# Kernel optimization log

Hardware: AMD Instinct MI355X
Metric: run time of the kernel (lower is better)

Reference implementation:

```python
"""Two-layer hybrid decoder trunk.

Each layer has three pre-RMSNorm residual sub-layers:
  1. parallel head-group token mixer (Hymba-style): one combined input projection whose
     columns are partitioned among three mixers, all reading the same normalised input:
       A) stick-breaking attention (8 heads x 64, strictly causal, no positional encoding)
       B) chunked spatial-gating MLP (gMLP SGU, 4 channel groups x 64, causal 128x128 per chunk)
       C) gated linear attention (GLA, 4 heads, dk=32, dv=64, low-rank data-dependent gate)
     the three group outputs are concatenated (512+256+256 = 1024) into one output projection.
  2. cross-attention (4 heads) into 256 fixed memory tokens.
  3. PEER product-key expert retrieval FFN (16384 single-neuron experts, 8 heads, top-16).
A final RMSNorm is applied to the residual stream.

Inputs : x (BATCH, SEQ, D_MODEL) float32, mem (BATCH, 256, D_MODEL) float32, per-layer
         parameters stacked on a leading DEPTH axis.
Output : (BATCH, SEQ, D_MODEL)
"""
import jax, jax.numpy as jnp
from jax import lax
import numpy as np

D_MODEL = 1024
BATCH = 16
SEQ = 2048
DEPTH = 2

N_MEM = 256
EPS = 1e-6

SB_HEADS = 8
SB_HEAD_DIM = 64
SB_WIDTH = SB_HEADS * SB_HEAD_DIM
SB_BLOCK = 128
SG_GROUPS = 4
SG_GROUP_DIM = 64
SG_WIDTH = SG_GROUPS * SG_GROUP_DIM
SG_CHUNK = 128
GLA_HEADS = 4
GLA_DK = 32
GLA_DV = 64
GLA_KEY_WIDTH = GLA_HEADS * GLA_DK
GLA_WIDTH = GLA_HEADS * GLA_DV
GLA_GATE_RANK = 16
GLA_TAU = 16.0
GLA_CHUNK = 128

MIX_WIDTH = SB_WIDTH + SG_WIDTH + GLA_WIDTH
IN_SPLITS = [SB_WIDTH, SB_WIDTH, SB_WIDTH,
             SG_WIDTH, SG_WIDTH,
             GLA_KEY_WIDTH, GLA_KEY_WIDTH,
             GLA_WIDTH, GLA_WIDTH,
             GLA_GATE_RANK]
IN_WIDTH = sum(IN_SPLITS)

X_HEADS = 4
X_HEAD_DIM = D_MODEL // X_HEADS

PEER_HEADS = 8
PEER_KEYS = 128
PEER_N = PEER_KEYS * PEER_KEYS
PEER_DQ = 128
PEER_TOPK = 16
PEER_TOKENS = 128


def rmsnorm(x, gain):
    xf = x.astype(jnp.float32)
    y = xf * lax.rsqrt(jnp.mean(xf * xf, axis=-1, keepdims=True) + EPS)
    return (y * gain.astype(jnp.float32)).astype(x.dtype)


def stick_breaking_attention(q, k, v):
    S = q.shape[2]
    scale = SB_HEAD_DIM ** -0.5
    outs = []
    for start in range(0, S, SB_BLOCK):
        end = start + SB_BLOCK
        kb, vb = k[:, :, :end], v[:, :, :end]
        z = jnp.einsum('bhtd,bhsd->bhts', q[:, :, start:end], kb).astype(jnp.float32) * scale
        t_pos = start + jnp.arange(SB_BLOCK)[:, None]
        s_pos = jnp.arange(end)[None, :]
        mask = s_pos < t_pos
        log_not = jnp.where(mask, jax.nn.log_sigmoid(-z), 0.0)
        later = lax.cumsum(log_not, axis=3, reverse=True) - log_not
        w = jnp.where(mask, jnp.exp(jax.nn.log_sigmoid(z) + later), 0.0)
        outs.append(jnp.einsum('bhts,bhsd->bhtd', w.astype(vb.dtype), vb))
    return jnp.concatenate(outs, axis=2)


def spatial_gating(u, v, v_gain, w_s, b_s):
    B, S, _ = u.shape
    u = jax.nn.gelu(u)
    v = rmsnorm(jax.nn.gelu(v), v_gain)
    v = v.reshape(B, S // SG_CHUNK, SG_CHUNK, SG_GROUPS, SG_GROUP_DIM)
    causal = jnp.tril(jnp.ones((SG_CHUNK, SG_CHUNK), dtype=bool))
    w = jnp.where(causal, w_s, jnp.zeros_like(w_s))
    mixed = jnp.einsum('gts,bcsgd->bctgd', w, v) + b_s.T[:, :, None]
    return u * mixed.reshape(B, S, SG_WIDTH)


def gated_linear_attention(q, k, v, log_a):
    B, H, S, dk = q.shape
    dv = v.shape[-1]
    n = S // GLA_CHUNK

    def chunks(t):
        t = t.astype(jnp.float32).reshape(B, H, n, GLA_CHUNK, t.shape[-1])
        return jnp.moveaxis(t, 2, 0)

    qc = chunks(q) * dk ** -0.5
    kc, vc, gc = chunks(k), chunks(v), chunks(log_a)
    causal = jnp.tril(jnp.ones((GLA_CHUNK, GLA_CHUNK), dtype=bool))[:, :, None]

    def step(state, inp):
        qi, ki, vi, gi = inp
        b = jnp.cumsum(gi, axis=2)
        o_inter = jnp.einsum('bhtk,bhkv->bhtv', qi * jnp.exp(b), state)
        diff = b[:, :, :, None, :] - b[:, :, None, :, :]
        decay = jnp.exp(jnp.where(causal, diff, -jnp.inf))
        scores = jnp.einsum('bhtk,bhsk,bhtsk->bhts', qi, ki, decay)
        o_intra = jnp.einsum('bhts,bhsv->bhtv', scores, vi)
        b_end = b[:, :, -1:, :]
        state = (jnp.exp(b_end[:, :, 0, :, None]) * state
                 + jnp.einsum('bhsk,bhsv->bhkv', ki * jnp.exp(b_end - b), vi))
        return state, o_inter + o_intra

    state0 = jnp.zeros((B, H, dk, dv), jnp.float32)
    _, o = lax.scan(step, state0, (qc, kc, vc, gc))
    o = jnp.moveaxis(o, 0, 2).reshape(B, H, S, dv)
    return o.astype(v.dtype)


def hybrid_mixer(h, w_in, sg_v_gain, sg_w_spatial, sg_b_spatial,
                 gla_w_gate, gla_b_gate, gla_out_gain, w_out):
    B, S, _ = h.shape
    proj = h @ w_in
    offsets = np.cumsum(IN_SPLITS)[:-1].tolist()
    sb_q, sb_k, sb_v, sg_u, sg_v, g_q, g_k, g_v, g_o, g_a = jnp.split(proj, offsets, axis=-1)

    def heads(t, n_heads):
        return t.reshape(B, S, n_heads, -1).transpose(0, 2, 1, 3)

    y_sb = stick_breaking_attention(heads(sb_q, SB_HEADS), heads(sb_k, SB_HEADS), heads(sb_v, SB_HEADS))
    y_sb = y_sb.transpose(0, 2, 1, 3).reshape(B, S, SB_WIDTH)

    y_sg = spatial_gating(sg_u, sg_v, sg_v_gain, sg_w_spatial, sg_b_spatial)

    log_a = jax.nn.log_sigmoid((g_a @ gla_w_gate + gla_b_gate).astype(jnp.float32)) / GLA_TAU
    y_gla = gated_linear_attention(heads(g_q, GLA_HEADS), heads(g_k, GLA_HEADS),
                                   heads(g_v, GLA_HEADS), heads(log_a, GLA_HEADS))
    y_gla = y_gla.transpose(0, 2, 1, 3)
    y_gla = rmsnorm(y_gla, gla_out_gain.reshape(GLA_HEADS, GLA_DV)).reshape(B, S, GLA_WIDTH)
    y_gla = y_gla * jax.nn.silu(g_o)

    return jnp.concatenate([y_sb, y_sg, y_gla], axis=-1) @ w_out


def memory_cross_attention(h, mem, mem_gain, w_q, w_kv, w_o):
    B, S, D = h.shape
    m = rmsnorm(mem, mem_gain)
    q = (h @ w_q).reshape(B, S, X_HEADS, X_HEAD_DIM)
    k, v = jnp.split(m @ w_kv, 2, axis=-1)
    k = k.reshape(B, -1, X_HEADS, X_HEAD_DIM)
    v = v.reshape(B, -1, X_HEADS, X_HEAD_DIM)
    s = jnp.einsum('bthd,bmhd->bhtm', q, k).astype(jnp.float32) * X_HEAD_DIM ** -0.5
    p = jax.nn.softmax(s, axis=-1).astype(v.dtype)
    o = jnp.einsum('bhtm,bmhd->bthd', p, v).reshape(B, S, D)
    return o @ w_o


def peer_ffn(h, w_q, sub_keys, expert_u, expert_v):
    B, S, D = h.shape
    tokens = h.reshape(-1, PEER_TOKENS, D)

    def block(xt):
        T = xt.shape[0]
        q = (xt @ w_q).reshape(T, PEER_HEADS, 2, PEER_DQ // 2)
        scores = jnp.einsum('thpd,hpnd->thpn', q, sub_keys).astype(jnp.float32)
        s_top, i_top = lax.top_k(scores, PEER_TOPK)
        cand = s_top[:, :, 0, :, None] + s_top[:, :, 1, None, :]
        cand_idx = i_top[:, :, 0, :, None] * PEER_KEYS + i_top[:, :, 1, None, :]
        c_s, c_i = lax.top_k(cand.reshape(T, PEER_HEADS, -1), PEER_TOPK)
        idx = jnp.take_along_axis(cand_idx.reshape(T, PEER_HEADS, -1), c_i, axis=-1)
        g = jax.nn.softmax(c_s, axis=-1).astype(xt.dtype)
        act = jax.nn.gelu(jnp.einsum('td,thkd->thk', xt, expert_u[idx]))
        return jnp.einsum('thk,thkd->td', g * act, expert_v[idx])

    return lax.map(block, tokens).reshape(B, S, D)


def setup_inputs(seed: int = 0) -> dict:
    key = jax.random.key(seed)
    ks = jax.random.split(key, 22)
    L, D = DEPTH, D_MODEL

    def nrm(k, shape, scale):
        return jax.random.normal(k, shape, jnp.float32) * scale

    def gain(k, shape):
        return 1.0 + 0.05 * jax.random.normal(k, shape, jnp.float32)

    return {
        'x': nrm(ks[0], (BATCH, SEQ, D), 1.0),
        'mem': nrm(ks[1], (BATCH, N_MEM, D), 1.0),
        'norm_mix': gain(ks[2], (L, D)),
        'w_in': nrm(ks[3], (L, D, IN_WIDTH), D ** -0.5),
        'sg_v_gain': gain(ks[4], (L, SG_WIDTH)),
        'sg_w_spatial': nrm(ks[5], (L, SG_GROUPS, SG_CHUNK, SG_CHUNK), SG_CHUNK ** -0.5),
        'sg_b_spatial': gain(ks[6], (L, SG_GROUPS, SG_CHUNK)),
        'gla_w_gate': nrm(ks[7], (L, GLA_GATE_RANK, GLA_KEY_WIDTH), GLA_GATE_RANK ** -0.5),
        'gla_b_gate': gain(ks[8], (L, GLA_KEY_WIDTH)),
        'gla_out_gain': gain(ks[9], (L, GLA_WIDTH)),
        'w_out': nrm(ks[10], (L, MIX_WIDTH, D), MIX_WIDTH ** -0.5),
        'norm_mem': gain(ks[11], (L, D)),
        'mem_gain': gain(ks[12], (L, D)),
        'w_cq': nrm(ks[13], (L, D, D), D ** -0.5),
        'w_ckv': nrm(ks[14], (L, D, 2 * D), D ** -0.5),
        'w_co': nrm(ks[15], (L, D, D), D ** -0.5),
        'norm_ffn': gain(ks[16], (L, D)),
        'peer_w_q': nrm(ks[17], (L, D, PEER_HEADS * PEER_DQ), D ** -0.5),
        'peer_sub_keys': nrm(ks[18], (L, PEER_HEADS, 2, PEER_KEYS, PEER_DQ // 2), (PEER_DQ // 2) ** -0.5),
        'peer_u': nrm(ks[19], (L, PEER_N, D), D ** -0.5),
        'peer_v': nrm(ks[20], (L, PEER_N, D), (PEER_HEADS * PEER_TOPK) ** -0.5),
        'final_gain': gain(ks[21], (D,)),
    }


def reference(x, mem, norm_mix, w_in, sg_v_gain, sg_w_spatial, sg_b_spatial,
              gla_w_gate, gla_b_gate, gla_out_gain, w_out, norm_mem, mem_gain,
              w_cq, w_ckv, w_co, norm_ffn, peer_w_q, peer_sub_keys, peer_u, peer_v,
              final_gain):
    for l in range(DEPTH):
        h = rmsnorm(x, norm_mix[l])
        x = x + hybrid_mixer(h, w_in[l], sg_v_gain[l], sg_w_spatial[l], sg_b_spatial[l],
                             gla_w_gate[l], gla_b_gate[l], gla_out_gain[l], w_out[l])
        h = rmsnorm(x, norm_mem[l])
        x = x + memory_cross_attention(h, mem, mem_gain[l], w_cq[l], w_ckv[l], w_co[l])
        h = rmsnorm(x, norm_ffn[l])
        x = x + peer_ffn(h, peer_w_q[l], peer_sub_keys[l], peer_u[l], peer_v[l])
    return rmsnorm(x, final_gain)
```

## Files before the change

kernel.hip:

```cpp
#include <hip/hip_runtime.h>
#include <hip/hip_cooperative_groups.h>
#include <cstdio>
#include <cstdint>
#include <cmath>
namespace cg = cooperative_groups;

#ifndef PHMASK
#define PHMASK 0xFFFF
#endif
#define EN(n) (((PHMASK) >> (n)) & 1)
#ifndef PROBE_REP_K
#define PROBE_REP_K (-2)
#endif
#ifndef MK_ONE_LAUNCH
#define MK_ONE_LAUNCH 1
#endif

#define LAS __attribute__((address_space(3)))
typedef unsigned short bf16_t;
typedef short bf16x8 __attribute__((ext_vector_type(8)));
typedef short s16x4 __attribute__((ext_vector_type(4)));
typedef short v4i16_t __attribute__((ext_vector_type(4)));
typedef float f32x4 __attribute__((ext_vector_type(4)));
typedef float f32x2 __attribute__((ext_vector_type(2)));
// ... 721 lines not shown
        LDS_SYNC();
        f32x16 o;
#pragma unroll
        for (int r = 0; r < 16; ++r) o[r] = 0.f;
        bf16x8 qf[2];
#pragma unroll
        for (int ks = 0; ks < 2; ++ks) qf[ks] = *(LAS const bf16x8*)(L + GL_QT + (tb * 32 + r32) * GQ_PITCH + (16 * ks + 8 * hh) * 2);
        for (int sb = 0; sb <= tb; ++sb) {
            f32x16 sT;
#pragma unroll
            for (int r = 0; r < 16; ++r) sT[r] = 0.f;
#pragma unroll
            for (int ks = 0; ks < 2; ++ks) { const bf16x8 kf = *(LAS const bf16x8*)(L + GL_KT + (sb * 32 + r32) * GQ_PITCH + (16 * ks + 8 * hh) * 2); sT = MFMA32(kf, qf[ks], sT); }
            if (sb == tb) {
#pragma unroll
                for (int r = 0; r < 16; ++r) if (crow(r, hh) > r32) sT[r] = 0.f;
            }
            const bf16x8 p0 = pack8(sT[0], sT[1], sT[2], sT[3], sT[4], sT[5], sT[6], sT[7]), p1 = pack8(sT[8], sT[9], sT[10], sT[11], sT[12], sT[13], sT[14], sT[15]);
#pragma unroll
            for (int s = 0; s < 2; ++s) {
                const LAS char* vb = L + GL_VV + (sb * 32 + 16 * s + 4 * hh + tq) * GV_PITCH + (dh * 32 + blk * 16) * 2 + tp * 8;
                const bf16x8 a = cat8(vtr(vb), vtr(vb + 8 * GV_PITCH));
                o = MFMA32(a, s == 0 ? p0 : p1, o);
            }
        }
#pragma unroll
        for (int ks = 0; ks < 2; ++ks) {
            const bf16x8 a = *(LAS const bf16x8*)(L + GL_ST + (dh * 32 + r32) * GS_PITCH + (16 * ks + 8 * hh) * 2);
            o = MFMA32(a, qf[ks], o);
        }
        if (tb == 0) {
#pragma unroll
            for (int ks = 0; ks < 8; ++ks) {
                const LAS char* kb = L + GL_KT + (16 * ks + 8 * hh + tq) * GQ_PITCH + (blk * 16) * 2 + tp * 8;
                const bf16x8 a = cat8(vtr(kb), vtr(kb + 4 * GQ_PITCH));
                const LAS char* vb = L + GL_VV + (16 * ks + 8 * hh + tq) * GV_PITCH + (dh * 32 + blk * 16) * 2 + tp * 8;
                const bf16x8 bfr = cat8(vtr(vb), vtr(vb + 4 * GV_PITCH));
                st = MFMA32(a, bfr, st);
            }
#pragma unroll
            for (int r = 0; r < 16; ++r) st[r] *= Dd[crow(r, hh)];
        }
        float ssq = 0.f;
#pragma unroll
        for (int r = 0; r < 16; ++r) ssq += o[r] * o[r];
        ssq += __shfl_xor(ssq, 32);
        if (hh == 0) SSQ[(tb * 32 + r32) * 2 + dh] = ssq;
        LDS_SYNC();
        {
            const int t = tb * 32 + r32; const float tot = SSQ[t * 2] + SSQ[t * 2 + 1]; const float rstd = 1.0f / sqrtf(tot * (1.0f / 64.0f) + EPS);
            const float* gn = INP(I_GLA_OG) + l * 256 + h * 64 + dh * 32 + 4 * hh;
            bf16_t* yo = YCAT + (m0 + t) * 1024 + 768 + h * 64 + dh * 32 + 4 * hh;
#pragma unroll
            for (int g = 0; g < 4; ++g) {
                const u32x2 gw = gov[g]; const f32x4 gg = *(const f32x4*)(gn + 8 * g);
                const float y0 = o[4 * g] * rstd * gg[0] * silu(bflo(gw.x)), y1 = o[4 * g + 1] * rstd * gg[1] * silu(bfhi(gw.x));
                const float y2 = o[4 * g + 2] * rstd * gg[2] * silu(bflo(gw.y)), y3 = o[4 * g + 3] * rstd * gg[3] * silu(bfhi(gw.y));
                u32x2 wv; wv.x = cvtpk(y0, y1); wv.y = cvtpk(y2, y3); *(u32x2*)(yo + 8 * g) = wv;
            }
        }
        if (tb == 0) {
#pragma unroll
            for (int g = 0; g < 4; ++g) { u32x2 wv; wv.x = cvtpk(st[4 * g], st[4 * g + 1]); wv.y = cvtpk(st[4 * g + 2], st[4 * g + 3]);
                *(LAS u32x2*)(L + GL_ST + (dh * 32 + r32) * GS_PITCH + (8 * g + 4 * hh) * 2) = wv; }
        }
        LDS_SYNC();
    }
#undef GC_LOAD
}

constexpr int XA_PITCH = 528;
template <int PITCH, int I0, int N> DI void xattn_load(const bf16_t* src, int tid, u32x4 (&v)[N]) {
    const bf16_t* p = src + (size_t)(tid >> 5) * PITCH + (tid & 31) * 8;
#pragma unroll
    for (int i = 0; i < N; ++i) v[i] = *(const u32x4*)(p + (size_t)(I0 + i) * 16 * PITCH);
}
template <int I0, int N> DI void xattn_store(LAS char* img, int tid, const u32x4 (&v)[N]) {
    LAS char* d = img + (tid >> 5) * XA_PITCH + (tid & 31) * 16;
#pragma unroll
    for (int i = 0; i < N; ++i) *(LAS u32x4*)(d + (I0 + i) * 16 * XA_PITCH) = v[i];
}
DI void xattn_unit(const Frame& F, const bf16_t* CQ, const bf16_t* Kl, const bf16_t* VTl, bf16_t* O, int pm, int h) {
    LAS char* img = (LAS char*)F.lds;
    const int lane = F.lane, r32 = lane & 31, hh = lane >> 5, b = pm >> 3;
    const size_t tok = (size_t)pm * 256 + F.wave * 32 + r32;
    { u32x4 sk[16]; xattn_load<1024, 0, 16>(Kl + (size_t)b * 256 * 1024 + h * 256, F.tid, sk); xattn_store<0, 16>(img, F.tid, sk); }
    const bf16_t* qrow = CQ + tok * 1024 + h * 256 + 8 * hh;
    bf16x8 qn = *(const bf16x8*)qrow;
    LDS_SYNC();
    u32x4 sv0[8]; xattn_load<256, 0, 8>(VTl + (size_t)(b * 4 + h) * 256 * 256, F.tid, sv0);
    f32x16 acc[8];
#pragma unroll
    for (int kb = 0; kb < 8; ++kb)
#pragma unroll
        for (int r = 0; r < 16; ++r) acc[kb][r] = 0.f;
#pragma unroll 1
    for (int ks = 0; ks < 16; ++ks) {
        const bf16x8 q = qn;
        qn = *(const bf16x8*)(qrow + 16 * (ks < 15 ? ks + 1 : ks));
        const LAS char* kp = img + r32 * XA_PITCH + (16 * ks + 8 * hh) * 2;
#pragma unroll
        for (int kb = 0; kb < 8; ++kb) acc[kb] = MFMA32(*(LAS const bf16x8*)(kp + kb * 32 * XA_PITCH), q, acc[kb]);
    }
    float mx = -INFINITY;
#pragma unroll
    for (int kb = 0; kb < 8; ++kb)
#pragma unroll
        for (int r = 0; r < 16; ++r) mx = fmaxf(mx, acc[kb][r]);
    mx = fmaxf(mx, __shfl_xor(mx, 32));
    float sum = 0.f;
#pragma unroll
    for (int kb = 0; kb < 8; ++kb)
#pragma unroll
        for (int r = 0; r < 16; ++r) { const float p = fexp2(acc[kb][r] - mx); acc[kb][r] = p; sum += p; }
    sum += __shfl_xor(sum, 32);
    const float inv = 1.0f / sum;
    bf16x8 pf[8][2];
#pragma unroll
    for (int kb = 0; kb < 8; ++kb) {
        pf[kb][0] = pack8(acc[kb][0], acc[kb][1], acc[kb][2], acc[kb][3], acc[kb][4], acc[kb][5], acc[kb][6], acc[kb][7]);
        pf[kb][1] = pack8(acc[kb][8], acc[kb][9], acc[kb][10], acc[kb][11], acc[kb][12], acc[kb][13], acc[kb][14], acc[kb][15]);
    }
    LDS_SYNC();
    { u32x4 sv1[8]; xattn_load<256, 8, 8>(VTl + (size_t)(b * 4 + h) * 256 * 256, F.tid, sv1); xattn_store<0, 8>(img, F.tid, sv0); xattn_store<8, 8>(img, F.tid, sv1); }
    LDS_SYNC();
    bf16_t* orow = O + tok * 1024 + h * 256 + 4 * hh;
#pragma unroll 1
    for (int db = 0; db < 8; ++db) {
        f32x16 o;
#pragma unroll
        for (int r = 0; r < 16; ++r) o[r] = 0.f;
#pragma unroll
        for (int kb = 0; kb < 8; ++kb)
#pragma unroll
            for (int s2 = 0; s2 < 2; ++s2) {
                const LAS char* vp = img + (db * 32 + r32) * XA_PITCH + (32 * kb + 16 * s2 + 4 * hh) * 2;
                const bf16x8 vf = cat8(*(LAS const s16x4*)vp, *(LAS const s16x4*)(vp + 16));
                o = MFMA32(vf, pf[kb][s2], o);
            }
#pragma unroll
        for (int g = 0; g < 4; ++g) { u32x2 w; w.x = cvtpk(o[4 * g] * inv, o[4 * g + 1] * inv); w.y = cvtpk(o[4 * g + 2] * inv, o[4 * g + 3] * inv); *(u32x2*)(orow + 32 * db + 8 * g) = w; }
    }
    LDS_SYNC();
}

DI unsigned key_pack(float v, unsigned tag, unsigned mask) { const unsigned b = __float_as_uint(v); const unsigned mono = b ^ ((unsigned)((int)b >> 31) | 0x80000000u); return (mono & ~mask) | tag; }
DI float key_val(unsigned k, unsigned mask) { const unsigned mono = k & ~mask; const unsigned b = (mono & 0x80000000u) ? (mono ^ 0x80000000u) : ~mono; return __uint_as_float(b); }
#define CE(a, b) do { const unsigned _h = (a) > (b) ? (a) : (b); const unsigned _l = (a) > (b) ? (b) : (a); (a) = _h; (b) = _l; } while (0)
#define SORT16_DESC(v) do { CE(v[0], v[1]); CE(v[2], v[3]); CE(v[0], v[2]); CE(v[1], v[3]); CE(v[1], v[2]); CE(v[4], v[5]); CE(v[6], v[7]); CE(v[4], v[6]); CE(v[5], v[7]); CE(v[5], v[6]); CE(v[0], v[4]); CE(v[2], v[6]); CE(v[2], v[4]); CE(v[1], v[5]); CE(v[3], v[7]); CE(v[3], v[5]); CE(v[1], v[2]); CE(v[3], v[4]); CE(v[5], v[6]); CE(v[8], v[9]); CE(v[10], v[11]); CE(v[8], v[10]); CE(v[9], v[11]); CE(v[9], v[10]); CE(v[12], v[13]); CE(v[14], v[15]); CE(v[12], v[14]); CE(v[13], v[15]); CE(v[13], v[14]); CE(v[8], v[12]); CE(v[10], v[14]); CE(v[10], v[12]); CE(v[9], v[13]); CE(v[11], v[15]); CE(v[11], v[13]); CE(v[9], v[10]); CE(v[11], v[12]); CE(v[13], v[14]); CE(v[0], v[8]); CE(v[4], v[12]); CE(v[4], v[8]); CE(v[2], v[10]); CE(v[6], v[14]); CE(v[6], v[10]); CE(v[2], v[4]); CE(v[6], v[8]); CE(v[10], v[12]); CE(v[1], v[9]); CE(v[5], v[13]); CE(v[5], v[9]); CE(v[3], v[11]); CE(v[7], v[15]); CE(v[7], v[11]); CE(v[3], v[5]); CE(v[7], v[9]); CE(v[11], v[13]); CE(v[1], v[2]); CE(v[3], v[4]); CE(v[5], v[6]); CE(v[7], v[8]); CE(v[9], v[10]); CE(v[11], v[12]); CE(v[13], v[14]); } while (0)
#define BITONIC16_DESC(v) do { CE(v[0], v[8]); CE(v[1], v[9]); CE(v[2], v[10]); CE(v[3], v[11]); CE(v[4], v[12]); CE(v[5], v[13]); CE(v[6], v[14]); CE(v[7], v[15]); CE(v[0], v[4]); CE(v[1], v[5]); CE(v[2], v[6]); CE(v[3], v[7]); CE(v[8], v[12]); CE(v[9], v[13]); CE(v[10], v[14]); CE(v[11], v[15]); CE(v[0], v[2]); CE(v[1], v[3]); CE(v[4], v[6]); CE(v[5], v[7]); CE(v[8], v[10]); CE(v[9], v[11]); CE(v[12], v[14]); CE(v[13], v[15]); CE(v[0], v[1]); CE(v[2], v[3]); CE(v[4], v[5]); CE(v[6], v[7]); CE(v[8], v[9]); CE(v[10], v[11]); CE(v[12], v[13]); CE(v[14], v[15]); } while (0)
#define MERGE_TOP16(T, v) do { _Pragma("unroll") for (int _i = 0; _i < 16; ++_i) T[_i] = T[_i] > v[15 - _i] ? T[_i] : v[15 - _i]; BITONIC16_T(T); } while (0)
DI void bitonic16(unsigned (&v)[16]) { BITONIC16_DESC(v); }
#define BITONIC16_T(T) bitonic16(T)
constexpr float RT_BIAS = 64.0f;
DI void route_level1(const bf16_t* PQ, const bf16_t* SK  , int tile, int h, int lane, unsigned (&tpk)[2][16]) {
    const int r32 = lane & 31, hh = lane >> 5; const size_t m = (size_t)tile * 32 + r32;
    bf16x8 qfa[2][4];
#pragma unroll
    for (int p = 0; p < 2; ++p)
#pragma unroll
        for (int ks = 0; ks < 4; ++ks) qfa[p][ks] = *(const bf16x8*)(PQ + m * 1024 + h * 128 + p * 64 + 16 * ks + 8 * hh);
    bf16x8 an[4];
#define RT_LOADA(p_, nb_) do { const bf16_t* skp_ = SK + ((size_t)(h * 2 + (p_)) * 128) * 64; _Pragma("unroll") for (int ks_ = 0; ks_ < 4; ++ks_) an[ks_] = *(const bf16x8*)(skp_ + (size_t)((nb_) * 32 + r32) * 64 + 16 * ks_ + 8 * hh); } while (0)
    RT_LOADA(0, 0);
#pragma unroll
    for (int p = 0; p < 2; ++p) {
        unsigned T[16];
#pragma unroll
        for (int i = 0; i < 16; ++i) T[i] = 0u;
#pragma unroll 1
        for (int nb = 0; nb < 4; ++nb) {
            bf16x8 a[4];
#pragma unroll
            for (int ks = 0; ks < 4; ++ks) a[ks] = an[ks];
            if (nb < 3) RT_LOADA(p, nb + 1); else if (p == 0) RT_LOADA(1, 0);
            f32x16 acc;
#pragma unroll
            for (int r = 0; r < 16; ++r) acc[r] = RT_BIAS;
#pragma unroll
            for (int ks = 0; ks < 4; ++ks) acc = MFMA32(a[ks], qfa[p][ks], acc);
            unsigned v[16];
            const unsigned tb_ = (unsigned)(nb * 32 + 4 * hh);
#pragma unroll
            for (int r = 0; r < 16; ++r) v[r] = (__float_as_uint(fmaxf(acc[r], 0.f)) & ~127u) | (tb_ + (unsigned)crow(r, 0));
            SORT16_DESC(v);
            MERGE_TOP16(T, v);
        }
        unsigned pv[16];
#pragma unroll
        for (int i = 0; i < 16; ++i) pv[i] = (unsigned)__shfl_xor((int)T[i], 32);
        MERGE_TOP16(T, pv);
#pragma unroll
        for (int i = 0; i < 16; ++i) tpk[p][i] = T[i];
    }
#undef RT_LOADA
}
DI void route_level2(const unsigned (&tpk)[2][16], size_t m, int h, int lane, int* IDX, float* Gw, unsigned* SCL, const LAS unsigned* SCT  , LAS char* scr  ) {
    { u32x4 w0, w1, w2, w3;
#pragma unroll
      for (int q = 0; q < 4; ++q) {
          w0[q] = (tpk[0][4 * q] & 127u) | ((tpk[0][4 * q + 1] & 127u) << 8) | ((tpk[0][4 * q + 2] & 127u) << 16) | ((tpk[0][4 * q + 3] & 127u) << 24);
          w1[q] = (tpk[1][4 * q] & 127u) | ((tpk[1][4 * q + 1] & 127u) << 8) | ((tpk[1][4 * q + 2] & 127u) << 16) | ((tpk[1][4 * q + 3] & 127u) << 24); }
      (void)w2; (void)w3;
      *(LAS u32x4*)(scr + lane * 48) = w0; *(LAS u32x4*)(scr + lane * 48 + 16) = w1; }
    float av[16], bv[16];
#pragma unroll
    for (int i = 0; i < 16; ++i) { av[i] = __uint_as_float(tpk[0][i] & ~127u); bv[i] = __uint_as_float(tpk[1][i] & ~127u); }
    unsigned cv[16];
#pragma unroll
    for (int i = 0; i < 16; ++i) cv[i] = 0u;
#pragma unroll
    for (int i = 0; i < 16; ++i)
#pragma unroll
        for (int jj = 0; jj < 16; ++jj) if ((i + 1) * (jj + 1) <= 16) {
            unsigned x = (__float_as_uint(av[i] + bv[jj]) & ~255u) | (unsigned)(i * 16 + jj);
#pragma unroll
            for (int pos = (i + 1) * (jj + 1) - 1; pos < 16; ++pos) CE(cv[pos], x);
        }
    const float cmax = __uint_as_float(cv[0] & ~255u);
    float e[16]; float sum = 0.f;
#pragma unroll
    for (int k = 0; k < 16; ++k) { e[k] = fexp2((__uint_as_float(cv[k] & ~255u) - cmax) * LOG2E); sum += e[k]; }
    const float inv = 1.0f / sum;
    int id[16];
#pragma unroll
    for (int k = 0; k < 16; ++k) {
        const unsigned ij = cv[k] & 255u;
        const unsigned n0 = *(LAS const unsigned char*)(scr + lane * 48 + (ij >> 4)), n1 = *(LAS const unsigned char*)(scr + lane * 48 + 16 + (ij & 15u));
        id[k] = (int)(n0 * 128u + n1);
    }
    { int* ip = IDX + m * 128 + h * 16;
#pragma unroll
      for (int k = 0; k < 16; k += 4) *(int4*)(ip + k) = make_int4(id[k], id[k + 1], id[k + 2], id[k + 3]);
      unsigned* sp = SCL + m * 128 + h * 16;
#pragma unroll
      for (int k = 0; k < 16; k += 4) { u32x4 w;
#pragma unroll
          for (int q = 0; q < 4; ++q) w[q] = SCT[id[k + q]];
          *(u32x4*)(sp + k) = w; }
      float* gp = Gw + m * 128 + h * 16;
#pragma unroll
      for (int k = 0; k < 16; k += 4) *(f32x4*)(gp + k) = (f32x4){e[k] * inv, e[k + 1] * inv, e[k + 2] * inv, e[k + 3] * inv}; }
}
DI void route_pair(const bf16_t* PQ, const bf16_t* SK, int* IDX, float* Gw, unsigned* SCL, const LAS unsigned* SCT, int tileA, int h, int lane, LAS char* scr) {
    unsigned tA[2][16], tB[2][16];
    route_level1(PQ, SK, tileA, h, lane, tA);
    route_level1(PQ, SK, tileA + 1, h, lane, tB);
    const bool hi = lane >= 32;
#pragma unroll
    for (int p = 0; p < 2; ++p)
#pragma unroll
        for (int i = 0; i < 16; ++i) tA[p][i] = hi ? tB[p][i] : tA[p][i];
    route_level2(tA, (size_t)(tileA + (hi ? 1 : 0)) * 32 + (lane & 31), h, lane, IDX, Gw, SCL, SCT, scr);
}

#define FP4PAIR(w, bsel) __builtin_amdgcn_cvt_scalef32_pk_f32_fp4((w), 1.0f, (bsel))
typedef __bf16 bf16p_t __attribute__((ext_vector_type(2)));
#define FP4BF(w, bsel) __builtin_amdgcn_cvt_scalef32_pk_bf16_fp4((w), 1.0f, (bsel))
#define DOT2(accf, xw, ub) accf = __builtin_amdgcn_fdot2_f32_bf16(__builtin_bit_cast(bf16p_t, (xw)), (ub), accf, false)
typedef int v8i_t __attribute__((ext_vector_type(8)));
typedef short s16x2_t __attribute__((ext_vector_type(2)));
DI f32x4 mfma_x4u4(const u32x4 a, const u32x4 b, const f32x4 c) {
    const v8i_t aa = {(int)a.x, (int)a.y, (int)a.z, (int)a.w, 0, 0, 0, 0}, bb = {(int)b.x, (int)b.y, (int)b.z, (int)b.w, 0, 0, 0, 0};
    return __builtin_amdgcn_mfma_scale_f32_16x16x128_f8f6f4(aa, bb, c, 4, 4, 0, 0x7F7F7F7F, 0, 0x7F7F7F7F);
}
DI void peer_wave(const Frame& F, const Args& args, bool last, const unsigned char* Ub, const unsigned char* Vb, const unsigned* SCL, const int* IDX, const float* Gw, bf16_t* XB, float* SS) {
    const int lane = F.lane, j16 = lane & 15, kb = lane >> 4;
    LAS unsigned char* xs = F.lds + F.wave * 1536;
    LAS unsigned char* zr = F.lds + NWAVES * 1536;
    { unsigned zz; asm volatile("v_mov_b32 %0, 0" : "=v"(zz)); *(LAS u32x4*)(zr + 16 * lane) = (u32x4){zz, zz, zz, zz}; }
    const LAS unsigned char* xrd = j16 < 3 ? xs + 512 * j16 + 16 * kb : zr;
    constexpr int UPITCH = 528;
    LAS unsigned char* stg = F.lds + 16384 + F.wave * (16 * UPITCH);
    LAS unsigned char* stw = stg + (lane >> 5) * UPITCH + 16 * (lane & 31);
    const LAS unsigned char* strd = stg + j16 * UPITCH + 16 * kb;
    u32x2 A[16], B[16];
    u32x4 UA[8], UB[8], UC[8];
#define PW_ISSUE(buf, tab, idv, sub) do { _Pragma("unroll") for (int i_ = 0; i_ < 16; ++i_) { const int e_ = __builtin_amdgcn_readlane(idv, (sub) * 16 + i_); buf[i_] = *(const u32x2*)((tab) + (size_t)e_ * 512 + 8 * lane); } } while (0)
#define PU_ISSUE(buf, idv, sub) do { _Pragma("unroll") for (int i_ = 0; i_ < 8; ++i_) { const int e_ = __shfl(idv, (sub) * 16 + 2 * i_ + (lane >> 5)); \
            buf[i_] = *(const u32x4*)(Ub + (size_t)e_ * 512 + 16 * (lane & 31)); } } while (0)
#define PU_DOTS(buf, sub, dreg) do { f32x4 c_ = {0.f, 0.f, 0.f, 0.f}; asm volatile("" ::: "memory"); \
        _Pragma("unroll") for (int i_ = 0; i_ < 8; ++i_) *(LAS u32x4*)(stw + i_ * (2 * UPITCH)) = buf[i_];        \
        _Pragma("unroll") for (int s_ = 0; s_ < 8; ++s_) { const u32x4 xq_ = *(const LAS u32x4*)(xrd + 64 * s_), bq_ = *(const LAS u32x4*)(strd + 64 * s_); c_ = mfma_x4u4(xq_, bq_, c_); } \
        const float dv_ = __shfl(fmaf(c_[2], xs3, fmaf(c_[1], xs2, c_[0] * xs1)), j16); if (kb == (sub)) dreg = dv_; } while (0)
#define PW_ACCUM(buf, cv, sub) do { _Pragma("unroll") for (int i_ = 0; i_ < 16; ++i_) { \
            const float cf_ = __builtin_bit_cast(float, __builtin_amdgcn_readlane(__builtin_bit_cast(int, cv), (sub) * 16 + i_)); const f32x2 cf2_ = {cf_, cf_}; \
            _Pragma("unroll") for (int q_ = 0; q_ < 2; ++q_) { acc[4 * q_] += cf2_ * FP4PAIR(buf[i_][q_], 0); acc[4 * q_ + 1] += cf2_ * FP4PAIR(buf[i_][q_], 1); acc[4 * q_ + 2] += cf2_ * FP4PAIR(buf[i_][q_], 2); acc[4 * q_ + 3] += cf2_ * FP4PAIR(buf[i_][q_], 3); } } } while (0)
    int m = F.gw;
    u32x4 xa = *(const u32x4*)(XB + (size_t)m * 1024 + 16 * lane), xb = *(const u32x4*)(XB + (size_t)m * 1024 + 16 * lane + 8);
    int id0 = IDX[(size_t)m * 128 + lane], id1 = IDX[(size_t)m * 128 + 64 + lane];
    float g0 = Gw[(size_t)m * 128 + lane], g1 = Gw[(size_t)m * 128 + 64 + lane];
    unsigned sc0 = SCL[(size_t)m * 128 + lane], sc1 = SCL[(size_t)m * 128 + 64 + lane];
    float ssl = lane < 16 ? SS[(size_t)m * 16 + lane] : 0.f;
    PU_ISSUE(UA, id0, 0);
#pragma unroll 1
    for (; m < MTOK; m += F.NGW) {
        unsigned xp[8];
#pragma unroll
        for (int i = 0; i < 4; ++i) { xp[i] = xa[i]; xp[4 + i] = xb[i]; }
        PU_ISSUE(UB, id0, 1); PU_ISSUE(UC, id0, 2);
        float xs1, xs2, xs3;
        {
          float xr_[16]; float am = 0.f;
#pragma unroll
          for (int i = 0; i < 8; ++i) { xr_[2 * i] = bflo(xp[i]); xr_[2 * i + 1] = bfhi(xp[i]); am = fmaxf(am, fmaxf(fabsf(xr_[2 * i]), fabsf(xr_[2 * i + 1]))); }
          am = wave_max(am);
          int eb = (int)((__builtin_bit_cast(unsigned, am) >> 23) & 0xFFu); eb = eb < 40 ? 40 : eb;
          xs1 = __builtin_bit_cast(float, (unsigned)(eb - 1) << 23); xs2 = xs1 * 0.25f; xs3 = xs1 * 0.03125f;
#pragma unroll
          for (int t = 0; t < 3; ++t) {
              const float sc_ = t == 0 ? xs1 : t == 1 ? xs2 : xs3;
              u32x2 w;
#pragma unroll
              for (int hw = 0; hw < 2; ++hw) {
                  unsigned ww = 0;
                  ww = __builtin_amdgcn_cvt_scalef32_pk_fp4_f32(ww, xr_[8 * hw + 0], xr_[8 * hw + 1], sc_, 0); ww = __builtin_amdgcn_cvt_scalef32_pk_fp4_f32(ww, xr_[8 * hw + 2], xr_[8 * hw + 3], sc_, 1);
                  ww = __builtin_amdgcn_cvt_scalef32_pk_fp4_f32(ww, xr_[8 * hw + 4], xr_[8 * hw + 5], sc_, 2); ww = __builtin_amdgcn_cvt_scalef32_pk_fp4_f32(ww, xr_[8 * hw + 6], xr_[8 * hw + 7], sc_, 3);
                  w[hw] = ww;
                  if (t < 2) {
                      const f32x2 q0 = __builtin_amdgcn_cvt_scalef32_pk_f32_fp4(ww, sc_, 0), q1 = __builtin_amdgcn_cvt_scalef32_pk_f32_fp4(ww, sc_, 1), q2 = __builtin_amdgcn_cvt_scalef32_pk_f32_fp4(ww, sc_, 2), q3 = __builtin_amdgcn_cvt_scalef32_pk_f32_fp4(ww, sc_, 3);
                      xr_[8 * hw + 0] -= q0.x; xr_[8 * hw + 1] -= q0.y; xr_[8 * hw + 2] -= q1.x; xr_[8 * hw + 3] -= q1.y; xr_[8 * hw + 4] -= q2.x; xr_[8 * hw + 5] -= q2.y; xr_[8 * hw + 6] -= q3.x; xr_[8 * hw + 7] -= q3.y;
                  }
              }
              *(LAS u32x2*)(xs + 512 * t + 8 * lane) = w;
          }
        }
        const float rstd = 1.0f / sqrtf(wave_sum(ssl) * (1.0f / 1024.0f) + EPS);
        float d0 = 0.f, d1 = 0.f;
        PU_DOTS(UA, 0, d0); PU_ISSUE(UA, id0, 3);
        PU_DOTS(UB, 1, d0); PU_ISSUE(UB, id1, 0);
        PU_DOTS(UC, 2, d0); PU_ISSUE(UC, id1, 1);
        PU_DOTS(UA, 3, d0); PU_ISSUE(UA, id1, 2);
        PU_DOTS(UB, 0, d1); PU_ISSUE(UB, id1, 3);
        PU_DOTS(UC, 1, d1); PW_ISSUE(A, Vb, id0, 0);
        PU_DOTS(UA, 2, d1);
        PU_DOTS(UB, 3, d1);
        const float c0 = g0 * gelu_tanh(d0 * (bflo(sc0) * rstd)) * bfhi(sc0), c1 = g1 * gelu_tanh(d1 * (bflo(sc1) * rstd)) * bfhi(sc1);
        const int mn = m + F.NGW < MTOK ? m + F.NGW : m;
        const u32x4 nxa = *(const u32x4*)(XB + (size_t)mn * 1024 + 16 * lane), nxb = *(const u32x4*)(XB + (size_t)mn * 1024 + 16 * lane + 8);
        const int nid0 = IDX[(size_t)mn * 128 + lane], nid1 = IDX[(size_t)mn * 128 + 64 + lane];
        const float ng0 = Gw[(size_t)mn * 128 + lane], ng1 = Gw[(size_t)mn * 128 + 64 + lane];
        const unsigned nsc0 = SCL[(size_t)mn * 128 + lane], nsc1 = SCL[(size_t)mn * 128 + 64 + lane];
        const float nssl = lane < 16 ? SS[(size_t)mn * 16 + lane] : 0.f;
        f32x2 acc[8];
#pragma unroll
        for (int q = 0; q < 8; ++q) acc[q] = (f32x2){0.f, 0.f};
        PW_ISSUE(B, Vb, id0, 1); PW_ACCUM(A, c0, 0);
        PW_ISSUE(A, Vb, id0, 2); PW_ACCUM(B, c0, 1);
        PW_ISSUE(B, Vb, id0, 3); PW_ACCUM(A, c0, 2);
        PW_ISSUE(A, Vb, id1, 0); PW_ACCUM(B, c0, 3);
        PW_ISSUE(B, Vb, id1, 1); PW_ACCUM(A, c1, 0);
        PW_ISSUE(A, Vb, id1, 2); PW_ACCUM(B, c1, 1);
        PW_ISSUE(B, Vb, id1, 3); PW_ACCUM(A, c1, 2);
        PU_ISSUE(UA, nid0, 0); PW_ACCUM(B, c1, 3);
        float xo[16]; float s = 0.f;
#pragma unroll
        for (int q = 0; q < 8; ++q) { xo[2 * q] = bflo(xp[q]) + acc[q].x; xo[2 * q + 1] = bfhi(xp[q]) + acc[q].y; }
        if (!last) {
            u32x4 w0, w1;
#pragma unroll
            for (int q = 0; q < 4; ++q) { w0[q] = cvtpk(xo[2 * q], xo[2 * q + 1]); w1[q] = cvtpk(xo[8 + 2 * q], xo[8 + 2 * q + 1]);
                s += (bflo(w0[q]) * bflo(w0[q]) + bfhi(w0[q]) * bfhi(w0[q])) + (bflo(w1[q]) * bflo(w1[q]) + bfhi(w1[q]) * bfhi(w1[q])); }
            s = wave_sum(s);
            *(u32x4*)(XB + (size_t)m * 1024 + 16 * lane) = w0; *(u32x4*)(XB + (size_t)m * 1024 + 16 * lane + 8) = w1;
            if (lane < 16) SS[(size_t)m * 16 + lane] = lane == 0 ? s : 0.f;
        } else {
#pragma unroll
            for (int q = 0; q < 16; ++q) s += xo[q] * xo[q];
            s = wave_sum(s);
            const float rf = 1.0f / sqrtf(s * (1.0f / 1024.0f) + EPS); const float* fg = INP(I_FINAL_G) + 16 * lane; float* xr = F.X + (size_t)m * 1024 + 16 * lane;
#pragma unroll
            for (int q = 0; q < 4; ++q) { const f32x4 gq = *(const f32x4*)(fg + 4 * q); *(f32x4*)(xr + 4 * q) = (f32x4){xo[4 * q], xo[4 * q + 1], xo[4 * q + 2], xo[4 * q + 3]} * rf * gq; }
        }
        xa = nxa; xb = nxb; id0 = nid0; id1 = nid1; g0 = ng0; g1 = ng1; sc0 = nsc0; sc1 = nsc1; ssl = nssl;
    }
#undef PW_ISSUE
#undef PU_ISSUE
#undef PU_DOTS
#undef PW_ACCUM
}

constexpr int PPL = 7;
constexpr int NPHASE = 1 + DEPTH * PPL;
__global__ void __launch_bounds__(NTHR, 2) trunk_fwd(Args args) {
    extern __shared__ __attribute__((aligned(16))) unsigned char lds_raw[];
    Frame F;
    F.lds = (LAS unsigned char*)lds_raw;
    F.tid = threadIdx.x; F.lane = F.tid & 63; F.wave = __builtin_amdgcn_readfirstlane(F.tid >> 6);
    F.bx = blockIdx.x; F.gw = F.bx * NWAVES + F.wave;
    F.X = args.out; F.ws = args.ws;
    const int lo = args.ph_lo, hi = args.ph_hi;
#if MK_ONE_LAUNCH
    volatile LAS unsigned* bst = (volatile LAS unsigned*)(F.lds + LDS_BYTES - 64);
    if (F.tid < 16) bst[F.tid] = 0u;
    __syncthreads();
    if (F.tid < 64) ((unsigned*)(args.ws + WS_CTL))[F.bx * 64 + F.tid] = 0u;
    cg::this_grid().sync();
    const XcdBarrier gbar = xcd_barrier_post((unsigned*)(args.ws + WS_CTL) + 4096, bst);
#endif
#define REFRESH() int t_ = threadIdx.x; asm volatile("" : "+v"(t_)); F.tid = t_; F.lane = t_ & 63; F.wave = __builtin_amdgcn_readfirstlane(t_ >> 6); \
    F.gw = F.bx * NWAVES + F.wave; size_t z_ = 0; asm volatile("" : "+s"(z_)); unsigned char* ws = args.ws + z_; F.ws = ws; \
    bf16_t* XB = (bf16_t*)(ws + WS_XB); float* SS = (float*)(ws + WS_SS); bf16_t* YC = (bf16_t*)(ws + WS_YCAT); bf16_t* PROJ = (bf16_t*)(ws + WS_PROJ); \
    bf16_t* CQ = PROJ; bf16_t* PP = (bf16_t*)(ws + WS_PROJ + 64 * MiB); int* IDX = (int*)(ws + WS_PROJ + 64 * MiB); float* GW = (float*)(ws + WS_PROJ + 80 * MiB); \
    bf16_t* Wl = (bf16_t*)(ws + WS_W + l * W_LAYER); bf16_t* Kl = (bf16_t*)(ws + WS_KMEM + (size_t)l * 16 * MiB); bf16_t* VTl = Kl + (size_t)4096 * 1024; \
    (void)XB; (void)SS; (void)YC; (void)PROJ; (void)CQ; (void)PP; (void)IDX; (void)GW; (void)Wl; (void)Kl; (void)VTl;
#pragma unroll 1
    for (int ph = lo; ph < hi; ++ph) {
        const int l = ph == 0 ? 0 : (ph - 1) / PPL, k = ph == 0 ? -1 : (ph - 1) % PPL;
        for (int rep = 0; rep < ((k == PROBE_REP_K) ? 2 : 1); ++rep) {
        if (rep) { WG_SYNC(); xcd_barrier(gbar); }
        switch (k) {
        case -1: if (EN(0)) { REFRESH(); p0_prologue(F, args); } break;
        case 0: case 3: case 5: if (EN(1)) {
            REFRESH();
            if (k == 0 && l == 0) {
#pragma unroll 1
                for (int l2 = 0; l2 < DEPTH; ++l2) {
                    bf16_t* W2 = (bf16_t*)(ws + WS_W + l2 * W_LAYER); bf16_t* K2 = (bf16_t*)(ws + WS_KMEM + (size_t)l2 * 16 * MiB);
                    pg8::Gemm g{(const bf16_t*)(ws + WS_MEMB), W2 + W_CKV / 2, 1024, 1024, 1024}; pg8::StaticOrder S; S.init(MMEM, 2048, F.G, (F.bx + 128 * l2) % F.G, 1024, 1024);
                    pg8::EpiKV E{K2, K2 + (size_t)4096 * 1024, (const float*)(ws + WS_RSTDM)};
                    pg8::gemm_phase<pg8::EpiKV, pg8::StaticOrder, true>(F.lds, g, S, E);
                }
            }
            const bf16_t* Bt = Wl + (k == 0 ? W_IN : k == 3 ? W_CQ : W_PQ) / 2; const int N = k == 0 ? NPROJ : 1024, ldc = k == 0 ? LDP : 1024;
            pg8::Gemm g{XB, Bt, 1024, 1024, 1024}; pg8::StaticOrder S; S.init(MTOK, N, F.G, F.bx, 1024, 1024);
            pg8::EpiBf16 E{k == 0 ? PROJ : CQ, ldc, SS, k == 3 ? 0.0625f * LOG2E : 1.0f, ldc};
            pg8::gemm_phase<pg8::EpiBf16, pg8::StaticOrder, true>(F.lds, g, S, E);
            if (k == 3) {
                pg8::Unit u;
                for (int i = 0; S.next(i, u); ++i) xattn_unit(F, CQ, Kl, VTl, YC, u.pm, u.pn);
            } else if (k == 5) {
                const bf16_t* SK = (const bf16_t*)(ws + WS_SUBK) + (size_t)l * 8 * 2 * 128 * 64;
                LAS unsigned* SCT = (LAS unsigned*)(F.lds + 65536);
                { const u32x4* src = (const u32x4*)(ws + WS_TAB + 32 * MiB + (size_t)l * 65536);
                  for (int i = F.tid; i < 4096; i += NTHR) *(LAS u32x4*)((LAS char*)SCT + 16 * i) = src[i];
                  LDS_SYNC(); }
                LAS char* scr = (LAS char*)F.lds + F.wave * 8192;
                pg8::Unit u;
                for (int i = 0; S.next(i, u); ++i)
                    route_pair(CQ, SK, IDX, GW, (unsigned*)(ws + WS_PROJ + 96 * MiB), SCT, u.pm * 8 + 2 * (F.wave & 3), 2 * u.pn + (F.wave >> 2), F.lane, scr);
            }
        } break;
        case 1: {
            REFRESH();
            if (F.bx < 64) { if (EN(2)) gla_chain(F, args, l, F.bx >> 2, F.bx & 3, PROJ, YC); }
            else {
                if (l == 0) {
                    const int wv = (F.bx - 64) * NWAVES + F.wave, nwv = (F.G - 64) * NWAVES;
                    transpose_list(F, args, (LAS float*)(F.lds + F.wave * 16384), wv, nwv, 1);
                    convert_tables(F, args, 0, wv, nwv); convert_tables(F, args, 1, wv, nwv);
                    WG_SYNC();
                }
                if (EN(3)) { for (int u = F.bx - 64; u < 256; u += F.G - 64) sgu_unit(F, args, l, u >> 4, u & 15, PROJ, YC); }
            }
            if (EN(4)) { LAS char* vl = (LAS char*)F.lds + F.wave * 8192; unsigned* ctr = (unsigned*)(ws + WS_CTL) + 15360 + 64 * l;
                for (;;) { int u0 = 0; if (F.lane == 0) u0 = (int)atomicAdd(ctr, 2u); u0 = __builtin_amdgcn_readfirstlane(u0); if (u0 >= BATCH * 8 * 32) break;
                    for (int u = u0; u < u0 + 2; ++u) sb_unit2(PROJ, YC, u >> 8, (u >> 5) & 7, u & 31, vl, F.lane); } }
        } break;
        case 2: case 4: if (EN(5)) {
            REFRESH();
            pg8::Gemm g{YC, Wl + (k == 2 ? W_OUT : W_CO) / 2, 1024, 1024, 1024}; pg8::StaticOrder S; S.init(MTOK, 1024, F.G, F.bx, 1024, 1024);
            pg8::EpiResid E{XB, SS};
            pg8::gemm_phase<pg8::EpiResid, pg8::StaticOrder, true>(F.lds, g, S, E);
        } break;
        default: if (EN(12)) {
            REFRESH();
            const unsigned char* Ub = ws + WS_TAB + (size_t)l * 16 * MiB; const unsigned char* Vb = Ub + 8 * MiB;
            peer_wave(F, args, l == DEPTH - 1, Ub, Vb, (const unsigned*)(ws + WS_PROJ + 96 * MiB), IDX, GW, XB, SS);
        } break;
        }
        }
        WG_SYNC();
#if MK_ONE_LAUNCH
        if (ph + 1 < hi) xcd_barrier(gbar);
#endif
    }
#undef REFRESH
}

extern "C" void kernel_launch(void* const* d_in, const int* in_sizes, int n_in, void* d_out, int out_size, void* d_ws, size_t ws_size, hipStream_t stream) {
    static int grid = 0;
    if (grid == 0) {
        if (n_in != 22 || out_size != MTOK * DM || ws_size < WS_END) { fprintf(stderr, "kernel_launch: unexpected problem (n_in %d out %d ws %zu)\n", n_in, out_size, ws_size); grid = -1; return; }
        int dev = 0, cus = 0, per_cu = 0;
        if (hipGetDevice(&dev) != hipSuccess || hipDeviceGetAttribute(&cus, hipDeviceAttributeMultiprocessorCount, dev) != hipSuccess) { grid = -1; return; }
        if (hipFuncSetAttribute((const void*)trunk_fwd, hipFuncAttributeMaxDynamicSharedMemorySize, LDS_BYTES) != hipSuccess) { fprintf(stderr, "kernel_launch: hipFuncSetAttribute failed\n"); grid = -1; return; }
        if (hipOccupancyMaxActiveBlocksPerMultiprocessor(&per_cu, (const void*)trunk_fwd, NTHR, LDS_BYTES) != hipSuccess || per_cu < 1) { fprintf(stderr, "kernel_launch: occupancy query says %d\n", per_cu); (void)hipGetLastError(); grid = -1; return; }
        if (cus * per_cu < GRID) { fprintf(stderr, "kernel_launch: built for a %d-workgroup resident grid, this device holds %d\n", GRID, cus * per_cu); grid = -1; return; }
        grid = GRID;
    }
    if (grid < 0) return;
    Args a{};
    for (int i = 0; i < 22; ++i) a.in[i] = (const float*)d_in[i];
    a.out = (float*)d_out; a.ws = (unsigned char*)d_ws;
#if MK_ONE_LAUNCH
    a.ph_lo = 0; a.ph_hi = NPHASE;
    void* kargs[] = {&a};
    hipError_t e = hipLaunchCooperativeKernel((const void*)trunk_fwd, dim3(grid), dim3(NTHR), kargs, LDS_BYTES, stream);
    if (e != hipSuccess) fprintf(stderr, "cooperative launch failed: %s (grid %d)\n", hipGetErrorString(e), grid);
#else
    for (int p = 0; p < NPHASE; ++p) { a.ph_lo = p; a.ph_hi = p + 1; hipLaunchKernelGGL(trunk_fwd, dim3(grid), dim3(NTHR), LDS_BYTES, stream, a); }
#endif
}
```

Measured before the change: 2.611 ms.

## Split PEER into U-dot and V-accumulate passes, fix routing key packing, memset control words

The PEER expert loop becomes two passes. The first computes every gated coefficient for the wave's tokens with two rotating U buffers instead of three and stores them in LDS. The second streams the V rows using those stored coefficients, which is meant to cut register pressure and give each pass a simpler prefetch pipeline. Routing scores now use a sign-aware monotone key packing instead of a +64 bias with a ReLU, so negative scores rank correctly. Zeroing of the barrier control words moves from in-kernel stores to a host hipMemsetAsync before the launch, which adds a small memset op to every call.

```diff
diff --git a/kernel.hip b/kernel.hip
--- a/kernel.hip
+++ b/kernel.hip
@@ -897,7 +897,6 @@
 #define MERGE_TOP16(T, v) do { _Pragma("unroll") for (int _i = 0; _i < 16; ++_i) T[_i] = T[_i] > v[15 - _i] ? T[_i] : v[15 - _i]; BITONIC16_T(T); } while (0)
 DI void bitonic16(unsigned (&v)[16]) { BITONIC16_DESC(v); }
 #define BITONIC16_T(T) bitonic16(T)
-constexpr float RT_BIAS = 64.0f;
 DI void route_level1(const bf16_t* PQ, const bf16_t* SK  , int tile, int h, int lane, unsigned (&tpk)[2][16]) {
     const int r32 = lane & 31, hh = lane >> 5; const size_t m = (size_t)tile * 32 + r32;
     bf16x8 qfa[2][4];
@@ -921,13 +920,12 @@
             if (nb < 3) RT_LOADA(p, nb + 1); else if (p == 0) RT_LOADA(1, 0);
             f32x16 acc;
 #pragma unroll
-            for (int r = 0; r < 16; ++r) acc[r] = RT_BIAS;
+            for (int r = 0; r < 16; ++r) acc[r] = 0.f;
 #pragma unroll
             for (int ks = 0; ks < 4; ++ks) acc = MFMA32(a[ks], qfa[p][ks], acc);
             unsigned v[16];
-            const unsigned tb_ = (unsigned)(nb * 32 + 4 * hh);
-#pragma unroll
-            for (int r = 0; r < 16; ++r) v[r] = (__float_as_uint(fmaxf(acc[r], 0.f)) & ~127u) | (tb_ + (unsigned)crow(r, 0));
+#pragma unroll
+            for (int r = 0; r < 16; ++r) v[r] = key_pack(acc[r], (unsigned)(nb * 32 + crow(r, hh)), 127u);
             SORT16_DESC(v);
             MERGE_TOP16(T, v);
         }
@@ -950,7 +948,7 @@
       *(LAS u32x4*)(scr + lane * 48) = w0; *(LAS u32x4*)(scr + lane * 48 + 16) = w1; }
     float av[16], bv[16];
 #pragma unroll
-    for (int i = 0; i < 16; ++i) { av[i] = __uint_as_float(tpk[0][i] & ~127u); bv[i] = __uint_as_float(tpk[1][i] & ~127u); }
+    for (int i = 0; i < 16; ++i) { av[i] = key_val(tpk[0][i], 127u); bv[i] = key_val(tpk[1][i], 127u); }
     unsigned cv[16];
 #pragma unroll
     for (int i = 0; i < 16; ++i) cv[i] = 0u;
@@ -958,14 +956,14 @@
     for (int i = 0; i < 16; ++i)
 #pragma unroll
         for (int jj = 0; jj < 16; ++jj) if ((i + 1) * (jj + 1) <= 16) {
-            unsigned x = (__float_as_uint(av[i] + bv[jj]) & ~255u) | (unsigned)(i * 16 + jj);
+            unsigned x = key_pack(av[i] + bv[jj], (unsigned)(i * 16 + jj), 255u);
 #pragma unroll
             for (int pos = (i + 1) * (jj + 1) - 1; pos < 16; ++pos) CE(cv[pos], x);
         }
-    const float cmax = __uint_as_float(cv[0] & ~255u);
+    const float cmax = key_val(cv[0], 255u);
     float e[16]; float sum = 0.f;
 #pragma unroll
-    for (int k = 0; k < 16; ++k) { e[k] = fexp2((__uint_as_float(cv[k] & ~255u) - cmax) * LOG2E); sum += e[k]; }
+    for (int k = 0; k < 16; ++k) { e[k] = fexp2((key_val(cv[k], 255u) - cmax) * LOG2E); sum += e[k]; }
     const float inv = 1.0f / sum;
     int id[16];
 #pragma unroll
@@ -1016,11 +1014,11 @@
     { unsigned zz; asm volatile("v_mov_b32 %0, 0" : "=v"(zz)); *(LAS u32x4*)(zr + 16 * lane) = (u32x4){zz, zz, zz, zz}; }
     const LAS unsigned char* xrd = j16 < 3 ? xs + 512 * j16 + 16 * kb : zr;
     constexpr int UPITCH = 528;
-    LAS unsigned char* stg = F.lds + 16384 + F.wave * (16 * UPITCH);
+    LAS unsigned char* stg = F.lds + 78848 + F.wave * (16 * UPITCH);
     LAS unsigned char* stw = stg + (lane >> 5) * UPITCH + 16 * (lane & 31);
     const LAS unsigned char* strd = stg + j16 * UPITCH + 16 * kb;
     u32x2 A[16], B[16];
-    u32x4 UA[8], UB[8], UC[8];
+    u32x4 UA[8], UB[8];
 #define PW_ISSUE(buf, tab, idv, sub) do { _Pragma("unroll") for (int i_ = 0; i_ < 16; ++i_) { const int e_ = __builtin_amdgcn_readlane(idv, (sub) * 16 + i_); buf[i_] = *(const u32x2*)((tab) + (size_t)e_ * 512 + 8 * lane); } } while (0)
 #define PU_ISSUE(buf, idv, sub) do { _Pragma("unroll") for (int i_ = 0; i_ < 8; ++i_) { const int e_ = __shfl(idv, (sub) * 16 + 2 * i_ + (lane >> 5)); \
             buf[i_] = *(const u32x4*)(Ub + (size_t)e_ * 512 + 16 * (lane & 31)); } } while (0)
@@ -1031,6 +1029,8 @@
 #define PW_ACCUM(buf, cv, sub) do { _Pragma("unroll") for (int i_ = 0; i_ < 16; ++i_) { \
             const float cf_ = __builtin_bit_cast(float, __builtin_amdgcn_readlane(__builtin_bit_cast(int, cv), (sub) * 16 + i_)); const f32x2 cf2_ = {cf_, cf_}; \
             _Pragma("unroll") for (int q_ = 0; q_ < 2; ++q_) { acc[4 * q_] += cf2_ * FP4PAIR(buf[i_][q_], 0); acc[4 * q_ + 1] += cf2_ * FP4PAIR(buf[i_][q_], 1); acc[4 * q_ + 2] += cf2_ * FP4PAIR(buf[i_][q_], 2); acc[4 * q_ + 3] += cf2_ * FP4PAIR(buf[i_][q_], 3); } } } while (0)
+    LAS float* cs = (LAS float*)(F.lds + 13312 + F.wave * 8192);
+    {
     int m = F.gw;
     u32x4 xa = *(const u32x4*)(XB + (size_t)m * 1024 + 16 * lane), xb = *(const u32x4*)(XB + (size_t)m * 1024 + 16 * lane + 8);
     int id0 = IDX[(size_t)m * 128 + lane], id1 = IDX[(size_t)m * 128 + 64 + lane];
@@ -1038,12 +1038,19 @@
     unsigned sc0 = SCL[(size_t)m * 128 + lane], sc1 = SCL[(size_t)m * 128 + 64 + lane];
     float ssl = lane < 16 ? SS[(size_t)m * 16 + lane] : 0.f;
     PU_ISSUE(UA, id0, 0);
+    int it = 0;
 #pragma unroll 1
-    for (; m < MTOK; m += F.NGW) {
+    for (; m < MTOK; m += F.NGW, ++it) {
         unsigned xp[8];
 #pragma unroll
         for (int i = 0; i < 4; ++i) { xp[i] = xa[i]; xp[4 + i] = xb[i]; }
-        PU_ISSUE(UB, id0, 1); PU_ISSUE(UC, id0, 2);
+        PU_ISSUE(UB, id0, 1);
+        const int mn = m + F.NGW < MTOK ? m + F.NGW : m;
+        const u32x4 nxa = *(const u32x4*)(XB + (size_t)mn * 1024 + 16 * lane), nxb = *(const u32x4*)(XB + (size_t)mn * 1024 + 16 * lane + 8);
+        const int nid0 = IDX[(size_t)mn * 128 + lane], nid1 = IDX[(size_t)mn * 128 + 64 + lane];
+        const float ng0 = Gw[(size_t)mn * 128 + lane], ng1 = Gw[(size_t)mn * 128 + 64 + lane];
+        const unsigned nsc0 = SCL[(size_t)mn * 128 + lane], nsc1 = SCL[(size_t)mn * 128 + 64 + lane];
+        const float nssl = lane < 16 ? SS[(size_t)mn * 16 + lane] : 0.f;
         float xs1, xs2, xs3;
         {
           float xr_[16]; float am = 0.f;
@@ -1072,21 +1079,34 @@
         }
         const float rstd = 1.0f / sqrtf(wave_sum(ssl) * (1.0f / 1024.0f) + EPS);
         float d0 = 0.f, d1 = 0.f;
-        PU_DOTS(UA, 0, d0); PU_ISSUE(UA, id0, 3);
-        PU_DOTS(UB, 1, d0); PU_ISSUE(UB, id1, 0);
-        PU_DOTS(UC, 2, d0); PU_ISSUE(UC, id1, 1);
-        PU_DOTS(UA, 3, d0); PU_ISSUE(UA, id1, 2);
-        PU_DOTS(UB, 0, d1); PU_ISSUE(UB, id1, 3);
-        PU_DOTS(UC, 1, d1); PW_ISSUE(A, Vb, id0, 0);
-        PU_DOTS(UA, 2, d1);
+        PU_DOTS(UA, 0, d0); PU_ISSUE(UA, id0, 2);
+        PU_DOTS(UB, 1, d0); PU_ISSUE(UB, id0, 3);
+        PU_DOTS(UA, 2, d0); PU_ISSUE(UA, id1, 0);
+        PU_DOTS(UB, 3, d0); PU_ISSUE(UB, id1, 1);
+        PU_DOTS(UA, 0, d1); PU_ISSUE(UA, id1, 2);
+        PU_DOTS(UB, 1, d1); PU_ISSUE(UB, id1, 3);
+        PU_DOTS(UA, 2, d1); PU_ISSUE(UA, nid0, 0);
         PU_DOTS(UB, 3, d1);
         const float c0 = g0 * gelu_tanh(d0 * (bflo(sc0) * rstd)) * bfhi(sc0), c1 = g1 * gelu_tanh(d1 * (bflo(sc1) * rstd)) * bfhi(sc1);
+        cs[it * 128 + lane] = c0; cs[it * 128 + 64 + lane] = c1;
+        xa = nxa; xb = nxb; id0 = nid0; id1 = nid1; g0 = ng0; g1 = ng1; sc0 = nsc0; sc1 = nsc1; ssl = nssl;
+    }
+    }
+    {
+    int m = F.gw;
+    u32x4 xa = *(const u32x4*)(XB + (size_t)m * 1024 + 16 * lane), xb = *(const u32x4*)(XB + (size_t)m * 1024 + 16 * lane + 8);
+    int id0 = IDX[(size_t)m * 128 + lane], id1 = IDX[(size_t)m * 128 + 64 + lane];
+    PW_ISSUE(A, Vb, id0, 0);
+    int it = 0;
+#pragma unroll 1
+    for (; m < MTOK; m += F.NGW, ++it) {
+        unsigned xp[8];
+#pragma unroll
+        for (int i = 0; i < 4; ++i) { xp[i] = xa[i]; xp[4 + i] = xb[i]; }
+        const float c0 = cs[it * 128 + lane], c1 = cs[it * 128 + 64 + lane];
         const int mn = m + F.NGW < MTOK ? m + F.NGW : m;
         const u32x4 nxa = *(const u32x4*)(XB + (size_t)mn * 1024 + 16 * lane), nxb = *(const u32x4*)(XB + (size_t)mn * 1024 + 16 * lane + 8);
         const int nid0 = IDX[(size_t)mn * 128 + lane], nid1 = IDX[(size_t)mn * 128 + 64 + lane];
-        const float ng0 = Gw[(size_t)mn * 128 + lane], ng1 = Gw[(size_t)mn * 128 + 64 + lane];
-        const unsigned nsc0 = SCL[(size_t)mn * 128 + lane], nsc1 = SCL[(size_t)mn * 128 + 64 + lane];
-        const float nssl = lane < 16 ? SS[(size_t)mn * 16 + lane] : 0.f;
         f32x2 acc[8];
 #pragma unroll
         for (int q = 0; q < 8; ++q) acc[q] = (f32x2){0.f, 0.f};
@@ -1097,7 +1117,7 @@
         PW_ISSUE(B, Vb, id1, 1); PW_ACCUM(A, c1, 0);
         PW_ISSUE(A, Vb, id1, 2); PW_ACCUM(B, c1, 1);
         PW_ISSUE(B, Vb, id1, 3); PW_ACCUM(A, c1, 2);
-        PU_ISSUE(UA, nid0, 0); PW_ACCUM(B, c1, 3);
+        PW_ISSUE(A, Vb, nid0, 0); PW_ACCUM(B, c1, 3);
         float xo[16]; float s = 0.f;
 #pragma unroll
         for (int q = 0; q < 8; ++q) { xo[2 * q] = bflo(xp[q]) + acc[q].x; xo[2 * q + 1] = bfhi(xp[q]) + acc[q].y; }
@@ -1117,7 +1137,8 @@
 #pragma unroll
             for (int q = 0; q < 4; ++q) { const f32x4 gq = *(const f32x4*)(fg + 4 * q); *(f32x4*)(xr + 4 * q) = (f32x4){xo[4 * q], xo[4 * q + 1], xo[4 * q + 2], xo[4 * q + 3]} * rf * gq; }
         }
-        xa = nxa; xb = nxb; id0 = nid0; id1 = nid1; g0 = ng0; g1 = ng1; sc0 = nsc0; sc1 = nsc1; ssl = nssl;
+        xa = nxa; xb = nxb; id0 = nid0; id1 = nid1;
+    }
     }
 #undef PW_ISSUE
 #undef PU_ISSUE
@@ -1139,9 +1160,8 @@
     volatile LAS unsigned* bst = (volatile LAS unsigned*)(F.lds + LDS_BYTES - 64);
     if (F.tid < 16) bst[F.tid] = 0u;
     __syncthreads();
-    if (F.tid < 64) ((unsigned*)(args.ws + WS_CTL))[F.bx * 64 + F.tid] = 0u;
+    const XcdBarrier gbar = xcd_barrier_post((unsigned*)(args.ws + WS_CTL) + 4096, bst);
     cg::this_grid().sync();
-    const XcdBarrier gbar = xcd_barrier_post((unsigned*)(args.ws + WS_CTL) + 4096, bst);
 #endif
 #define REFRESH() int t_ = threadIdx.x; asm volatile("" : "+v"(t_)); F.tid = t_; F.lane = t_ & 63; F.wave = __builtin_amdgcn_readfirstlane(t_ >> 6); \
     F.gw = F.bx * NWAVES + F.wave; size_t z_ = 0; asm volatile("" : "+s"(z_)); unsigned char* ws = args.ws + z_; F.ws = ws; \
@@ -1239,6 +1259,7 @@
     for (int i = 0; i < 22; ++i) a.in[i] = (const float*)d_in[i];
     a.out = (float*)d_out; a.ws = (unsigned char*)d_ws;
 #if MK_ONE_LAUNCH
+    if (hipMemsetAsync((char*)d_ws + WS_CTL, 0, 65536, stream) != hipSuccess) { fprintf(stderr, "kernel_launch: memset of the control words failed\n"); return; }
     a.ph_lo = 0; a.ph_hi = NPHASE;
     void* kargs[] = {&a};
     hipError_t e = hipLaunchCooperativeKernel((const void*)trunk_fwd, dim3(grid), dim3(NTHR), kargs, LDS_BYTES, stream);
```

Measured after the change: 2.566 ms. About the same (-1.7%).
